# Optimization experiments

Hardware: AMD Instinct MI355X
Metric: run time of the kernel (lower is better)

Reference implementation:

```python
"""Hybrid streaming encoder trunk: DEPTH layers, one inference step serving two request groups with shared weights.

Each layer (pre-RMSNorm, plain residual adds):
  1. parallel head-group mixer: one combined input projection D_MODEL -> [B_gate | C_gate | V | U];
     group A (short gated conv, 512 channels): yA = B_gate * causal_dwconv3(C_gate * V)
     group B (S5 diagonal SSM, 32 groups x 16 channels, one 64-dim complex state per group):
        h_t = Abar h_{t-1} + Bbar u_t (lax.associative_scan), y = Re(C h) + D u, y = gelu(y) * sigmoid(gelu(y) W_glu)
     per-group RMSNorm, concat [yA | yB], one output projection.
  2. memory cross-attention (4 heads, head dim 256) into 256 memory tokens (K/V from RMSNorm(mem)).
  3. squared-ReLU MLP (hidden 4*D_MODEL).
Final RMSNorm.

Inputs:
  x_prompt (BATCH, SEQ, D_MODEL), x_sample (DEC_BATCH, DEC_SEQ, D_MODEL), mem_prompt (BATCH, 256, D_MODEL)
  state_conv   (DEPTH, DEC_BATCH, 2, 512)           last 2 conv-input rows (C_gate*V)
  state_ssm_re (DEPTH, DEC_BATCH, 32, 64)           real part of S5 state
  state_ssm_im (DEPTH, DEC_BATCH, 32, 64)           imaginary part of S5 state
  cache_mem_k  (DEPTH, DEC_BATCH, 256, 4, 256)      memory keys
  cache_mem_v  (DEPTH, DEC_BATCH, 256, 4, 256)      memory values
  followed by the per-layer stacked weights.
Output tuple:
  (y_prompt (BATCH, SEQ, D_MODEL),
   y_sample (DEC_BATCH, DEC_SEQ, D_MODEL),
   new_conv_prompt   (DEPTH, BATCH, 2, 512),
   new_ssm_re_prompt (DEPTH, BATCH, 32, 64),
   new_ssm_im_prompt (DEPTH, BATCH, 32, 64),
   new_mem_k_prompt  (DEPTH, BATCH, 256, 4, 256),
   new_mem_v_prompt  (DEPTH, BATCH, 256, 4, 256),
   new_conv_sample   (DEPTH, DEC_BATCH, 2, 512),
   new_ssm_re_sample (DEPTH, DEC_BATCH, 32, 64),
   new_ssm_im_sample (DEPTH, DEC_BATCH, 32, 64))
"""
import math
import jax, jax.numpy as jnp
from jax import lax

D_MODEL = 1024
BATCH = 32
SEQ = 2048
DEPTH = 2
DEC_BATCH = 16
DEC_SEQ = 64

MIX_WIDTH = D_MODEL
CONV_CH = MIX_WIDTH // 2
SSM_WIDTH = MIX_WIDTH - CONV_CH
CONV_K = 3
SSM_GROUP = 16
SSM_GROUPS = SSM_WIDTH // SSM_GROUP
SSM_STATE = 64
IN_PROJ_WIDTH = 3 * CONV_CH + SSM_WIDTH
N_MEM = 256
MEM_HEADS = 4
MEM_HEAD_DIM = D_MODEL // MEM_HEADS
D_FF = 4 * D_MODEL
EPS = 1e-6
DT_MIN = 1e-3
DT_MAX = 1e-1
A_RE_MAX = -1e-4


def _rmsnorm(x, g):
    x32 = x.astype(jnp.float32)
    inv = lax.rsqrt(jnp.mean(x32 * x32, axis=-1, keepdims=True) + EPS)
    return (x32 * inv * g.astype(jnp.float32)).astype(x.dtype)


def _short_conv(b_gate, c_gate, v, conv_state, conv_w):
    xin = c_gate * v
    s = xin.shape[1]
    xp = jnp.concatenate([conv_state.astype(xin.dtype), xin], axis=1)
    out = conv_w[0] * xp[:, 0:s]
    for k in range(1, CONV_K):
        out = out + conv_w[k] * xp[:, k:k + s]
    return b_gate * out, xp[:, -(CONV_K - 1):]


def _lin_combine(e1, e2):
    a1, b1 = e1
    a2, b2 = e2
    return (a1 * a2, a2 * b1 + b2)


def _s5(u, h0_re, h0_im, a_re, a_im, log_dt, b_re, b_im, c_re, c_im, d_skip, w_glu):
    f32 = jnp.float32
    bsz, s, _ = u.shape
    u32 = u.astype(f32).reshape(bsz, s, SSM_GROUPS, SSM_GROUP)
    lam = lax.complex(jnp.minimum(a_re.astype(f32), A_RE_MAX), a_im.astype(f32))
    dt = jnp.exp(log_dt.astype(f32))[:, None]
    a_bar = jnp.exp(lam * dt)
    b_mat = lax.complex(b_re.astype(f32), b_im.astype(f32))
    b_bar = ((a_bar - 1.0) / lam)[:, :, None] * b_mat
    bu = jnp.einsum('bsgh,gph->bsgp', u32.astype(jnp.complex64), b_bar)
    h0 = lax.complex(h0_re.astype(f32), h0_im.astype(f32))
    bu = bu.at[:, 0].add(a_bar * h0)
    a_el = jnp.broadcast_to(a_bar, (1, s) + a_bar.shape)
    _, h = lax.associative_scan(_lin_combine, (a_el, bu), axis=1)
    c_mat = lax.complex(c_re.astype(f32), c_im.astype(f32))
    y = jnp.real(jnp.einsum('bsgp,ghp->bsgh', h, c_mat)) + d_skip.astype(f32).reshape(SSM_GROUPS, SSM_GROUP) * u32
    y = jax.nn.gelu(y.reshape(bsz, s, SSM_WIDTH))
    y = y * jax.nn.sigmoid(y @ w_glu.astype(f32))
    h_last = h[:, -1]
    return (y.astype(u.dtype), jnp.real(h_last).astype(h0_re.dtype), jnp.imag(h_last).astype(h0_re.dtype))


def _mem_kv(mem, g_mem, w_k, w_v):
    b, m, _ = mem.shape
    mn = _rmsnorm(mem, g_mem)
    k = (mn @ w_k).reshape(b, m, MEM_HEADS, MEM_HEAD_DIM)
    v = (mn @ w_v).reshape(b, m, MEM_HEADS, MEM_HEAD_DIM)
    return k, v


def _mem_attend(xn, mem_k, mem_v, w_q, w_o):
    b, s, _ = xn.shape
    q = (xn @ w_q).reshape(b, s, MEM_HEADS, MEM_HEAD_DIM)
    scores = jnp.einsum('bshd,bmhd->bhsm', q, mem_k).astype(jnp.float32) / math.sqrt(MEM_HEAD_DIM)
    probs = jax.nn.softmax(scores, axis=-1).astype(xn.dtype)
    o = jnp.einsum('bhsm,bmhd->bshd', probs, mem_v).reshape(b, s, D_MODEL)
    return o @ w_o


def _layer(x, mem_k, mem_v, conv_state, h_re, h_im,
           g_mix, w_in, conv_w, a_re, a_im, log_dt, b_re, b_im, c_re, c_im, d_skip, w_glu,
           g_grp_a, g_grp_b, w_out, g_xattn, w_q, w_o, g_mlp, w_up, w_down):
    xn = _rmsnorm(x, g_mix)
    proj = xn @ w_in
    b_gate, c_gate, v, u = jnp.split(proj, [CONV_CH, 2 * CONV_CH, 3 * CONV_CH], axis=-1)
    y_a, new_conv = _short_conv(b_gate, c_gate, v, conv_state, conv_w)
    y_b, new_re, new_im = _s5(u, h_re, h_im, a_re, a_im, log_dt, b_re, b_im, c_re, c_im, d_skip, w_glu)
    y = jnp.concatenate([_rmsnorm(y_a, g_grp_a), _rmsnorm(y_b, g_grp_b)], axis=-1)
    x = x + y @ w_out
    x = x + _mem_attend(_rmsnorm(x, g_xattn), mem_k, mem_v, w_q, w_o)
    hdn = jnp.square(jax.nn.relu(_rmsnorm(x, g_mlp) @ w_up))
    x = x + hdn @ w_down
    return x, new_conv, new_re, new_im


def setup_inputs(seed: int = 0) -> dict:
    key = jax.random.key(seed)
    ks = jax.random.split(key, 40)
    f32 = jnp.float32

    def nrm(k, shape, fan_in):
        return jax.random.normal(k, shape, f32) * fan_in ** -0.5

    def gain(k, shape):
        return 1.0 + 0.02 * jax.random.normal(k, shape, f32)

    L, G, P, H = DEPTH, SSM_GROUPS, SSM_STATE, SSM_GROUP
    a_im_base = jnp.pi * jnp.arange(P, dtype=f32)
    return {
        "x_prompt": jax.random.normal(ks[0], (BATCH, SEQ, D_MODEL), f32),
        "x_sample": jax.random.normal(ks[1], (DEC_BATCH, DEC_SEQ, D_MODEL), f32),
        "mem_prompt": jax.random.normal(ks[2], (BATCH, N_MEM, D_MODEL), f32),
        "state_conv": jax.random.normal(ks[3], (L, DEC_BATCH, CONV_K - 1, CONV_CH), f32),
        "state_ssm_re": 0.5 * jax.random.normal(ks[4], (L, DEC_BATCH, G, P), f32),
        "state_ssm_im": 0.5 * jax.random.normal(ks[5], (L, DEC_BATCH, G, P), f32),
        "cache_mem_k": jax.random.normal(ks[6], (L, DEC_BATCH, N_MEM, MEM_HEADS, MEM_HEAD_DIM), f32),
        "cache_mem_v": jax.random.normal(ks[7], (L, DEC_BATCH, N_MEM, MEM_HEADS, MEM_HEAD_DIM), f32),
        "g_mix": gain(ks[8], (L, D_MODEL)),
        "w_in": nrm(ks[9], (L, D_MODEL, IN_PROJ_WIDTH), D_MODEL),
        "conv_w": nrm(ks[10], (L, CONV_K, CONV_CH), CONV_K),
        "ssm_a_re": -0.5 + 0.01 * jax.random.normal(ks[11], (L, G, P), f32),
        "ssm_a_im": a_im_base + 0.01 * jax.random.normal(ks[12], (L, G, P), f32),
        "ssm_log_dt": jax.random.uniform(ks[13], (L, G), f32, math.log(DT_MIN), math.log(DT_MAX)),
        "ssm_b_re": nrm(ks[14], (L, G, P, H), 2 * H),
        "ssm_b_im": nrm(ks[15], (L, G, P, H), 2 * H),
        "ssm_c_re": nrm(ks[16], (L, G, H, P), 2 * P),
        "ssm_c_im": nrm(ks[17], (L, G, H, P), 2 * P),
        "ssm_d": jax.random.normal(ks[18], (L, SSM_WIDTH), f32),
        "w_glu": nrm(ks[19], (L, SSM_WIDTH, SSM_WIDTH), SSM_WIDTH),
        "g_grp_a": gain(ks[20], (L, CONV_CH)),
        "g_grp_b": gain(ks[21], (L, SSM_WIDTH)),
        "w_out": nrm(ks[22], (L, MIX_WIDTH, D_MODEL), MIX_WIDTH),
        "g_xattn": gain(ks[23], (L, D_MODEL)),
        "g_mem": gain(ks[24], (L, D_MODEL)),
        "w_q": nrm(ks[25], (L, D_MODEL, D_MODEL), D_MODEL),
        "w_k": nrm(ks[26], (L, D_MODEL, D_MODEL), D_MODEL),
        "w_v": nrm(ks[27], (L, D_MODEL, D_MODEL), D_MODEL),
        "w_o": nrm(ks[28], (L, D_MODEL, D_MODEL), D_MODEL),
        "g_mlp": gain(ks[29], (L, D_MODEL)),
        "w_up": nrm(ks[30], (L, D_MODEL, D_FF), D_MODEL),
        "w_down": nrm(ks[31], (L, D_FF, D_MODEL), D_FF),
        "g_final": gain(ks[32], (D_MODEL,)),
    }


def reference(x_prompt, x_sample, mem_prompt, state_conv, state_ssm_re, state_ssm_im,
              cache_mem_k, cache_mem_v,
              g_mix, w_in, conv_w, ssm_a_re, ssm_a_im, ssm_log_dt, ssm_b_re, ssm_b_im,
              ssm_c_re, ssm_c_im, ssm_d, w_glu, g_grp_a, g_grp_b, w_out,
              g_xattn, g_mem, w_q, w_k, w_v, w_o, g_mlp, w_up, w_down, g_final):
    bp = x_prompt.shape[0]
    xp = x_prompt
    xs = x_sample
    conv_p, re_p, im_p, mk_p, mv_p = [], [], [], [], []
    conv_s, re_s, im_s = [], [], []
    zero_conv = jnp.zeros((bp, CONV_K - 1, CONV_CH), x_prompt.dtype)
    zero_h = jnp.zeros((bp, SSM_GROUPS, SSM_STATE), x_prompt.dtype)
    for l in range(DEPTH):
        lw = (g_mix[l], w_in[l], conv_w[l], ssm_a_re[l], ssm_a_im[l], ssm_log_dt[l],
              ssm_b_re[l], ssm_b_im[l], ssm_c_re[l], ssm_c_im[l], ssm_d[l], w_glu[l],
              g_grp_a[l], g_grp_b[l], w_out[l], g_xattn[l], w_q[l], w_o[l],
              g_mlp[l], w_up[l], w_down[l])
        mk, mv = _mem_kv(mem_prompt, g_mem[l], w_k[l], w_v[l])
        xp, c_new, r_new, i_new = _layer(xp, mk, mv, zero_conv, zero_h, zero_h, *lw)
        conv_p.append(c_new)
        re_p.append(r_new)
        im_p.append(i_new)
        mk_p.append(mk)
        mv_p.append(mv)
        xs, c_new, r_new, i_new = _layer(xs, cache_mem_k[l], cache_mem_v[l], state_conv[l],
                                         state_ssm_re[l], state_ssm_im[l], *lw)
        conv_s.append(c_new)
        re_s.append(r_new)
        im_s.append(i_new)
    y_prompt = _rmsnorm(xp, g_final)
    y_sample = _rmsnorm(xs, g_final)
    return (y_prompt, y_sample,
            jnp.stack(conv_p), jnp.stack(re_p), jnp.stack(im_p), jnp.stack(mk_p), jnp.stack(mv_p),
            jnp.stack(conv_s), jnp.stack(re_s), jnp.stack(im_s))
```

## Files before the change

### kernel.hip

```cpp
#include <hip/hip_runtime.h>
#include <hip/hip_cooperative_groups.h>
#include <cstdio>
#include <cstdint>
namespace cg = cooperative_groups;
#define NO_SMALL 1
#ifndef REP_PREP
#define REP_PREP 1
#endif
#ifndef REP_SCAN
#define REP_SCAN 1
#endif
#ifndef REP_ATTN
#define REP_ATTN 1
#endif
#ifndef REP_UP
#define REP_UP 1
#endif

#define LAS __attribute__((address_space(3)))
#define GAS __attribute__((address_space(1)))
typedef unsigned short bf16_t;
typedef short bf16x8 __attribute__((ext_vector_type(8)));
typedef short bf16x4 __attribute__((ext_vector_type(4)));
typedef float f32x2 __attribute__((ext_vector_type(2)));
// ... 515 lines not shown
        const float gsc = gain ? ((const GAS float*)gain)[kk] * gscale : gscale; scr[kk * 33 + (lane & 31)] = v * gsc; }
    LDS_WAIT();
    const int c = lane & 7;
#pragma unroll
    for (int j = 0; j < 4; ++j) { const int n = (lane >> 3) + 8 * j; const LAS float* s = scr + (8 * c) * 33 + n;
        u32x4 o; o.x = cvt_pk_bf16(s[0 * 33], s[1 * 33]); o.y = cvt_pk_bf16(s[2 * 33], s[3 * 33]); o.z = cvt_pk_bf16(s[4 * 33], s[5 * 33]); o.w = cvt_pk_bf16(s[6 * 33], s[7 * 33]);
        *(GAS u32x4*)(WT + (size_t)(dn0 + n) * ldt + dk0 + 8 * c) = o; }
    LDS_WAIT();
}
__device__ __forceinline__ float convert_row(const float* src, bf16_t* dst, int lane) {
    const GAS f32x4* xr = (const GAS f32x4*)src + lane; f32x4 v[4]; float s = 0.f;
#pragma unroll
    for (int j = 0; j < 4; ++j) { v[j] = xr[64 * j]; s += (v[j][0] * v[j][0] + v[j][1] * v[j][1]) + (v[j][2] * v[j][2] + v[j][3] * v[j][3]); }
    GAS u32x2* o = (GAS u32x2*)dst + lane;
#pragma unroll
    for (int j = 0; j < 4; ++j) { u32x2 w; w.x = cvt_pk_bf16(v[j][0], v[j][1]); w.y = cvt_pk_bf16(v[j][2], v[j][3]); o[64 * j] = w; }
    return wave_sum(s);
}
constexpr int PI_IN = 1024, PI_GLU = 128, PI_SQ = 512, PI_UP = 2048, PI_CV = 2048;
constexpr int PI_LAYER = PI_IN + PI_GLU + 5 * PI_SQ + 2 * PI_UP + PI_CV;

__device__ __forceinline__ void prep_phase(unsigned char* ws, LAS unsigned char* lds, int gw, int NGW, int wave, int lane) {
    const KTab in = ktab();
    LAS float* scr = (LAS float*)(lds + wave * 8704);
    for (int it = gw; it < DEPTH * PI_LAYER; it += NGW) {
        const int l = it / PI_LAYER; int r = it - l * PI_LAYER;
        unsigned char* wl = ws + WS_W + (size_t)l * W_LAYER;
        if (r < PI_IN) { const int kb = r >> 6, nb = r & 63;
            transpose_item(as_global(in[I_WIN]) + (size_t)l * D * 2048, 2048, 64 * kb, inproj_src_col(32 * nb), as_global(in[I_GMIX]) + l * D + 64 * kb, 1.0f, (bf16_t*)(wl + W_IN), D, 32 * nb, 64 * kb, scr, lane); continue; }
        r -= PI_IN;
        if (r < PI_GLU) { const int kb = r >> 4, nb = r & 15;
            transpose_item(as_global(in[I_WGLU]) + (size_t)l * CH * CH, CH, 64 * kb, 32 * nb, nullptr, 1.0f, (bf16_t*)(wl + W_GLU), CH, 32 * nb, 64 * kb, scr, lane); continue; }
        r -= PI_GLU;
        if (r < PI_SQ) { const int kb = r >> 5, nb = r & 31, dk0 = 64 * kb;
            const float* gn = dk0 < 512 ? as_global(in[I_GB]) + l * CH + dk0 : as_global(in[I_GA]) + l * CH + dk0 - 512;
            transpose_item(as_global(in[I_WOUT]) + (size_t)l * D * D, D, (dk0 + 512) & 1023, 32 * nb, gn, 1.0f, (bf16_t*)(wl + W_OUT), D, 32 * nb, dk0, scr, lane); continue; }
        r -= PI_SQ;
        if (r < PI_SQ) { const int kb = r >> 5, nb = r & 31;
            transpose_item(as_global(in[I_WQ]) + (size_t)l * D * D, D, 64 * kb, 32 * nb, as_global(in[I_GX]) + l * D + 64 * kb, 0.0625f, (bf16_t*)(wl + W_Q), D, 32 * nb, 64 * kb, scr, lane); continue; }
        r -= PI_SQ;
        if (r < PI_SQ) { const int kb = r >> 5, nb = r & 31;
            transpose_item(as_global(in[I_WK]) + (size_t)l * D * D, D, 64 * kb, 32 * nb, as_global(in[I_GMEM]) + l * D + 64 * kb, 1.0f, (bf16_t*)(wl + W_KV), D, 32 * nb, 64 * kb, scr, lane); continue; }
        r -= PI_SQ;
        if (r < PI_SQ) { const int kb = r >> 5, nb = r & 31;
            transpose_item(as_global(in[I_WV]) + (size_t)l * D * D, D, 64 * kb, 32 * nb, as_global(in[I_GMEM]) + l * D + 64 * kb, 1.0f, (bf16_t*)(wl + W_KV), D, 1024 + 32 * nb, 64 * kb, scr, lane); continue; }
        r -= PI_SQ;
        if (r < PI_SQ) { const int kb = r >> 5, nb = r & 31;
            transpose_item(as_global(in[I_WO]) + (size_t)l * D * D, D, 64 * kb, 32 * nb, nullptr, 1.0f, (bf16_t*)(wl + W_O), D, 32 * nb, 64 * kb, scr, lane); continue; }
        r -= PI_SQ;
        if (r < PI_UP) { const int kb = r >> 7, nb = r & 127;
            transpose_item(as_global(in[I_WUP]) + (size_t)l * D * DFF, DFF, 64 * kb, 32 * nb, as_global(in[I_GMLP]) + l * D + 64 * kb, 1.0f, (bf16_t*)(wl + W_UP), D, 32 * nb, 64 * kb, scr, lane); continue; }
        r -= PI_UP;
        if (r < PI_UP) { const int kb = r >> 5, nb = r & 31;
            transpose_item(as_global(in[I_WDOWN]) + (size_t)l * DFF * D, D, 64 * kb, 32 * nb, nullptr, 1.0f, (bf16_t*)(wl + W_DOWN), DFF, 32 * nb, 64 * kb, scr, lane); continue; }
        r -= PI_UP;
        { const int kb = r >> 5, nb = r & 31;
            transpose_item(as_global(in[I_CV]) + (size_t)l * TMS * D, D, 64 * kb, 32 * nb, nullptr, 1.0f, (bf16_t*)(ws + WS_VTC) + (size_t)l * D * TMS, TMS, 32 * nb, 64 * kb, scr, lane); }
    }
    float* ss0 = ss_arr(ws, 0); float* invm = invmem_arr(ws);
    for (int m0 = gw * 2; m0 < T; m0 += NGW * 2) {
        const float* src = m0 < TP ? as_global(in[I_XP]) + (size_t)m0 * D : as_global(in[I_XS]) + (size_t)(m0 - TP) * D;
        const GAS f32x4* xr = (const GAS f32x4*)src + lane; f32x4 v[8]; float s0 = 0.f, s1 = 0.f;
#pragma unroll
        for (int j = 0; j < 8; ++j) v[j] = xr[64 * j];
#pragma unroll
        for (int j = 0; j < 4; ++j) { s0 += (v[j][0] * v[j][0] + v[j][1] * v[j][1]) + (v[j][2] * v[j][2] + v[j][3] * v[j][3]);
            s1 += (v[4 + j][0] * v[4 + j][0] + v[4 + j][1] * v[4 + j][1]) + (v[4 + j][2] * v[4 + j][2] + v[4 + j][3] * v[4 + j][3]); }
        GAS u32x2* o = (GAS u32x2*)((bf16_t*)(ws + WS_XB) + (size_t)m0 * D) + lane;
#pragma unroll
        for (int j = 0; j < 8; ++j) { u32x2 w; w.x = cvt_pk_bf16(v[j][0], v[j][1]); w.y = cvt_pk_bf16(v[j][2], v[j][3]); o[64 * j] = w; }
        s0 = wave_sum(s0); s1 = wave_sum(s1);
        if (lane == 0) { ((GAS float*)ss0)[m0] = s0; ((GAS float*)ss0)[m0 + 1] = s1; }
    }
    for (int m = T + gw; m < T + TM + 2 * TMS; m += NGW) {
        if (m < T) { const float* src = m < TP ? as_global(in[I_XP]) + (size_t)m * D : as_global(in[I_XS]) + (size_t)(m - TP) * D;
            const float s = convert_row(src, (bf16_t*)(ws + WS_XB) + (size_t)m * D, lane); if (lane == 0) ((GAS float*)ss0)[m] = s; }
        else if (m < T + TM) { const int mm = m - T; const float s = convert_row(as_global(in[I_MEM]) + (size_t)mm * D, (bf16_t*)(ws + WS_MNB) + (size_t)mm * D, lane);
            if (lane == 0) ((GAS float*)invm)[mm] = rsqrtf(s * (1.0f / D) + EPS); }
        else { const int mm = m - T - TM; (void)convert_row(as_global(in[I_CK]) + (size_t)mm * D, (bf16_t*)(ws + WS_KC) + (size_t)mm * D, lane); }
    }
    {
        float* sm = (float*)(ws + WS_SMALL); const int gt = gw * 64 + lane, NT = NGW * 64;
#define SMCOPY(off, idx, n) for (int i = gt; i < (n); i += NT) ((GAS float*)sm)[(off) + i] = ((const GAS float*)in[idx])[i]
        SMCOPY(SM_ARE, I_ARE, 4096); SMCOPY(SM_AIM, I_AIM, 4096); SMCOPY(SM_LOGDT, I_LOGDT, 64); SMCOPY(SM_BRE, I_BRE, 65536); SMCOPY(SM_BIM, I_BIM, 65536);
        SMCOPY(SM_CRE, I_CRE, 65536); SMCOPY(SM_CIM, I_CIM, 65536); SMCOPY(SM_SD, I_SD, 1024); SMCOPY(SM_CONVW, I_CONVW, 3072); SMCOPY(SM_SCONV, I_SCONV, 32768);
        SMCOPY(SM_SRE, I_SRE, 65536); SMCOPY(SM_SIM, I_SIM, 65536); SMCOPY(SM_GFIN, I_GFIN, 1024);
#undef SMCOPY
    }
    { float* z = ss_arr(ws, 1); const size_t n = (size_t)8 * T; for (size_t i = (size_t)gw * 64 + lane; i < n; i += (size_t)NGW * 64) ((GAS float*)z)[i] = 0.f; }
}

__device__ __forceinline__ float gelu_tanh(float x) {
    const float u = 0.7978845608f * (x + 0.044715f * x * x * x);
    const float e = __expf(2.0f * u);
    const float th = 1.0f - 2.0f * __builtin_amdgcn_rcpf(e + 1.0f);
    return 0.5f * x * (1.0f + th);
}
__device__ __forceinline__ void sincos_small(float x, float& s, float& c) {
    const float q = rintf(x * 0.63661977236f);
    float r = fmaf(-q, 1.57079637050628662109375f, x); r = fmaf(-q, -4.37113900018624283e-8f, r);
    const float r2 = r * r;
    const float sp = r + r * r2 * (-1.0f / 6 + r2 * (1.0f / 120 + r2 * (-1.0f / 5040 + r2 * (1.0f / 362880))));
    const float cp = 1.0f + r2 * (-0.5f + r2 * (1.0f / 24 + r2 * (-1.0f / 720 + r2 * (1.0f / 40320 + r2 * (-1.0f / 3628800)))));
    const int qi = (int)q & 3;
    s = (qi == 0) ? sp : (qi == 1) ? cp : (qi == 2) ? -sp : -cp;
    c = (qi == 0) ? cp : (qi == 1) ? -sp : (qi == 2) ? -cp : sp;
}
constexpr int BU_STRIDE = 528, H_STRIDE = 272, SCAN_LDS_WAVE = 16 * BU_STRIDE + 16 * H_STRIDE;

__device__ __forceinline__ void scan_item(unsigned char* ws, float* out, int l, int item, LAS unsigned char* wl, int lane_in) {
    int lane = lane_in; asm volatile("" : "+v"(lane));
    const GAS float* sm = (const GAS float*)(ws + WS_SMALL);
    int b, g, row0, nblk; const bool prompt = item < NB * 32;
    if (prompt) { b = item >> 5; g = item & 31; row0 = b * SEQ; nblk = SEQ / 16; }
    else { const int i2 = item - NB * 32; b = i2 >> 5; g = i2 & 31; row0 = TP + b * DSEQ; nblk = DSEQ / 16; }
    const bf16_t* U = (const bf16_t*)(ws + WS_U); bf16_t* YG = (bf16_t*)(ws + WS_YG);
    const int lg = l * 32 + g, p = lane, t16 = lane & 15, q = lane >> 4;
    const float are = fminf(sm[SM_ARE + lg * 64 + p], -1e-4f), aim = sm[SM_AIM + lg * 64 + p];
    const float dt = expf(sm[SM_LOGDT + lg]);
    float sn, cs; sincos_small(aim * dt, sn, cs);
    const float mag = expf(are * dt), abr = mag * cs, abi = mag * sn;
    const float nr = abr - 1.0f, ni = abi, den = 1.0f / (are * are + aim * aim);
    const float c0 = (nr * are + ni * aim) * den, c1 = (ni * are - nr * aim) * den;
    bf16x8 af[8];
#pragma unroll
    for (int f = 0; f < 8; ++f) {
        const int i = 16 * f + t16, ps = i >> 1, cc = i & 1;
        const float k0 = __shfl(c0, ps), k1 = __shfl(c1, ps);
        u32x4 w = (u32x4){0u, 0u, 0u, 0u};
        if (q < 2) {
            const GAS f32x4* br = (const GAS f32x4*)(sm + SM_BRE + ((size_t)lg * 64 + ps) * 16 + 8 * q); const GAS f32x4* bi = (const GAS f32x4*)(sm + SM_BIM + ((size_t)lg * 64 + ps) * 16 + 8 * q);
            const f32x4 r0 = br[0], r1 = br[1], i0 = bi[0], i1 = bi[1];
            f32x4 v0, v1;
            if (cc == 0) { v0 = k0 * r0 - k1 * i0; v1 = k0 * r1 - k1 * i1; } else { v0 = k0 * i0 + k1 * r0; v1 = k0 * i1 + k1 * r1; }
            w.x = cvt_pk_bf16(v0[0], v0[1]); w.y = cvt_pk_bf16(v0[2], v0[3]); w.z = cvt_pk_bf16(v1[0], v1[1]); w.w = cvt_pk_bf16(v1[2], v1[3]);
        }
        af[f] = __builtin_bit_cast(bf16x8, w);
    }
    bf16x8 cf[4];
#pragma unroll
    for (int s = 0; s < 4; ++s) {
        const int p0 = 16 * s + 4 * q;
        const f32x4 cr = *(const GAS f32x4*)(sm + SM_CRE + ((size_t)lg * 16 + t16) * 64 + p0), ci = *(const GAS f32x4*)(sm + SM_CIM + ((size_t)lg * 16 + t16) * 64 + p0);
        u32x4 w; w.x = cvt_pk_bf16(cr[0], -ci[0]); w.y = cvt_pk_bf16(cr[1], -ci[1]); w.z = cvt_pk_bf16(cr[2], -ci[2]); w.w = cvt_pk_bf16(cr[3], -ci[3]);
        cf[s] = __builtin_bit_cast(bf16x8, w);
    }
    const f32x4 dsk = *(const GAS f32x4*)(sm + SM_SD + l * CH + g * 16 + 4 * q);
    float hre = 0.f, him = 0.f;
    if (!prompt) { hre = sm[SM_SRE + (((size_t)l * NDB + b) * 32 + g) * 64 + p]; him = sm[SM_SIM + (((size_t)l * NDB + b) * 32 + g) * 64 + p]; }
    LAS unsigned char* BU = wl; LAS unsigned char* HB = wl + 16 * BU_STRIDE;
    const char* ubase = (const char*)U + (size_t)row0 * CH * 2; char* ybase = (char*)YG + (size_t)row0 * CH * 2;
    const unsigned lo8 = (unsigned)((t16 * CH + g * 16 + 8 * (q & 1)) * 2), lo4 = (unsigned)((t16 * CH + g * 16 + 4 * q) * 2);
    constexpr size_t BSTEP = (size_t)16 * CH * 2;
    constexpr int PD = 6;
    u32x4 ubuf[PD]; u32x2 ebuf[PD];
#pragma unroll
    for (int j = 0; j < PD; ++j) { ubuf[j] = (u32x4){0u, 0u, 0u, 0u}; ebuf[j] = (u32x2){0u, 0u};
        if (j < nblk) { const char* un = ubase + (size_t)j * BSTEP; if (q < 2) ubuf[j] = *(const GAS u32x4*)(un + lo8); ebuf[j] = *(const GAS u32x2*)(un + lo4); } }
    for (int tb0 = 0; tb0 < nblk; tb0 += PD) {
#pragma unroll
        for (int j = 0; j < PD; ++j) {
            const int tb = tb0 + j;
            if (tb < nblk) {
                const u32x4 ubc = ubuf[j]; const u32x2 uec = ebuf[j];
                if (tb + PD < nblk) { const char* un = ubase + (size_t)(tb + PD) * BSTEP; if (q < 2) ubuf[j] = *(const GAS u32x4*)(un + lo8); ebuf[j] = *(const GAS u32x2*)(un + lo4); }
                const bf16x8 bfrag = __builtin_bit_cast(bf16x8, ubc);
#pragma unroll
                for (int f = 0; f < 8; ++f) {
                    const f32x4 r = __builtin_amdgcn_mfma_f32_16x16x32_bf16(af[f], bfrag, (f32x4){0.f, 0.f, 0.f, 0.f}, 0, 0, 0);
                    *(LAS f32x4*)(BU + t16 * BU_STRIDE + (16 * f + 4 * q) * 4) = r;
                }
                LDS_WAIT();
                f32x2 buv[16];
#pragma unroll
                for (int t = 0; t < 16; ++t) buv[t] = *(const LAS f32x2*)(BU + t * BU_STRIDE + p * 8);
#pragma unroll
                for (int t = 0; t < 16; ++t) {
                    const float nre = fmaf(abr, hre, fmaf(-abi, him, buv[t][0])), nim = fmaf(abr, him, fmaf(abi, hre, buv[t][1]));
                    hre = nre; him = nim;
                    *(LAS unsigned*)(HB + t * H_STRIDE + p * 4) = cvt_pk_bf16(hre, him);
                }
                LDS_WAIT();
                f32x4 y = (f32x4){0.f, 0.f, 0.f, 0.f};
#pragma unroll
                for (int s2 = 0; s2 < 4; ++s2) {
                    const bf16x8 hf = *(const LAS bf16x8*)(HB + t16 * H_STRIDE + (32 * s2 + 8 * q) * 2);
                    y = __builtin_amdgcn_mfma_f32_16x16x32_bf16(cf[s2], hf, y, 0, 0, 0);
                }
                const float u0 = bf_lo(uec.x), u1 = bf_hi(uec.x), u2 = bf_lo(uec.y), u3 = bf_hi(uec.y);
                const float g0 = gelu_tanh(y[0] + dsk[0] * u0), g1 = gelu_tanh(y[1] + dsk[1] * u1), g2 = gelu_tanh(y[2] + dsk[2] * u2), g3 = gelu_tanh(y[3] + dsk[3] * u3);
                u32x2 w; w.x = cvt_pk_bf16(g0, g1); w.y = cvt_pk_bf16(g2, g3);
                *(GAS u32x2*)(ybase + (size_t)tb * BSTEP + lo4) = w;
                LDS_WAIT();
            }
        }
    }
    GAS float* outg = (GAS float*)out;
    if (prompt) { outg[O_REP + (((size_t)l * NB + b) * 32 + g) * 64 + p] = hre; outg[O_IMP + (((size_t)l * NB + b) * 32 + g) * 64 + p] = him; }
    else { outg[O_RES + (((size_t)l * NDB + b) * 32 + g) * 64 + p] = hre; outg[O_IMS + (((size_t)l * NDB + b) * 32 + g) * 64 + p] = him; }
}
__device__ __forceinline__ void conv_run(unsigned char* ws, int l, int run, int lane_in) {
    int lane = lane_in; asm volatile("" : "+v"(lane));
    const GAS float* sm = (const GAS float*)(ws + WS_SMALL);
    const bf16_t* XIN = (const bf16_t*)(ws + WS_XIN); const bf16_t* BG = (const bf16_t*)(ws + WS_BG); bf16_t* YCAT = (bf16_t*)(ws + WS_YCAT);
    const int row0 = run * 64, c0 = lane * 8;
    f32x4 w0a, w0b, w1a, w1b, w2a, w2b;
    { const GAS float* cw = sm + SM_CONVW + (size_t)l * 3 * CH + c0; w0a = *(const GAS f32x4*)cw; w0b = *(const GAS f32x4*)(cw + 4); w1a = *(const GAS f32x4*)(cw + CH); w1b = *(const GAS f32x4*)(cw + CH + 4);
      w2a = *(const GAS f32x4*)(cw + 2 * CH); w2b = *(const GAS f32x4*)(cw + 2 * CH + 4); }
    f32x4 p2a, p2b, p1a, p1b;
    const bool seq_start = row0 < TP ? ((row0 & (SEQ - 1)) == 0) : true;
    if (!seq_start) { unpack8(*(const GAS u32x4*)(XIN + (size_t)(row0 - 2) * CH + c0), p2a, p2b); unpack8(*(const GAS u32x4*)(XIN + (size_t)(row0 - 1) * CH + c0), p1a, p1b); }
    else if (row0 < TP) { p2a = p2b = p1a = p1b = (f32x4){0.f, 0.f, 0.f, 0.f}; }
    else { const int b = (row0 - TP) >> 6; const GAS float* st = sm + SM_SCONV + ((size_t)(l * NDB + b) * 2) * CH + c0;
        p2a = *(const GAS f32x4*)st; p2b = *(const GAS f32x4*)(st + 4); p1a = *(const GAS f32x4*)(st + CH); p1b = *(const GAS f32x4*)(st + CH + 4); }
    for (int tb = 0; tb < 64; tb += 8) {
        u32x4 xr[8], br[8];
#pragma unroll
        for (int j = 0; j < 8; ++j) { const size_t o = (size_t)(row0 + tb + j) * CH + c0; xr[j] = *(const GAS u32x4*)(XIN + o); br[j] = *(const GAS u32x4*)(BG + o); }
#pragma unroll
        for (int j = 0; j < 8; ++j) {
            f32x4 xa, xb, ba, bb; unpack8(xr[j], xa, xb); unpack8(br[j], ba, bb);
            f32x4 ya = ba * (w0a * p2a + w1a * p1a + w2a * xa), yb = bb * (w0b * p2b + w1b * p1b + w2b * xb);
            float s = 0.f;
#pragma unroll
            for (int e = 0; e < 4; ++e) s += ya[e] * ya[e] + yb[e] * yb[e];
            s = wave_sum(s);
            const float inv = rsqrtf(s * (1.0f / CH) + EPS);
            store8_bf16(YCAT + (size_t)(row0 + tb + j) * D + 512 + c0, ya * inv, yb * inv);
            p2a = p1a; p2b = p1b; p1a = xa; p1b = xb;
        }
    }
}

constexpr int KST = 528, VST = 520;
__device__ __forceinline__ void attn_phase(unsigned char* ws, int l, LAS unsigned char* lds, int G, int bid) {
    int tid = threadIdx.x; asm volatile("" : "+v"(tid));
    const int wave = __builtin_amdgcn_readfirstlane(tid >> 6);
    const bf16_t* Q = (const bf16_t*)(ws + WS_Q); bf16_t* O = (bf16_t*)(ws + WS_O);
    const int NU = NB * 4 * 8 + NDB * 4;
    for (int u = bid; u < NU; u += G) {
        int qrow0, nq, ldv; const bf16_t* Kp; const bf16_t* Vp; int h;
        if (u < NB * 32) { const int b = u >> 5; h = (u >> 3) & 3; const int qt = u & 7; qrow0 = b * SEQ + qt * 256; nq = 256;
            Kp = (const bf16_t*)(ws + WS_KB) + (size_t)l * TM * D + (size_t)(b * NMEM) * D + h * 256; Vp = (const bf16_t*)(ws + WS_VT) + (size_t)l * D * TM + (size_t)(h * 256) * TM + b * NMEM; ldv = TM; }
        else { const int i = u - NB * 32, b = i >> 2; h = i & 3; qrow0 = TP + b * DSEQ; nq = DSEQ;
            Kp = (const bf16_t*)(ws + WS_KC) + (size_t)l * TMS * D + (size_t)(b * NMEM) * D + h * 256; Vp = (const bf16_t*)(ws + WS_VTC) + (size_t)l * D * TMS + (size_t)(h * 256) * TMS + b * NMEM; ldv = TMS; }
        const bool active = wave * 32 < nq;
        __syncthreads();
        int t2 = tid; asm volatile("" : "+v"(t2));
        {
            const int c = t2 & 31, rr = t2 >> 5; const unsigned off = (unsigned)((rr * D + c * 8) * 2); const char* kb = (const char*)Kp;
            LAS unsigned char* ld0 = lds + rr * KST + c * 16;
#pragma unroll
            for (int hb = 0; hb < 4; ++hb) {
                u32x4 v[4];
#pragma unroll
                for (int i = 0; i < 4; ++i) v[i] = *(const GAS u32x4*)(kb + (size_t)(16 * (hb * 4 + i)) * D * 2 + off);
#pragma unroll
                for (int i = 0; i < 4; ++i) *(LAS u32x4*)(ld0 + 16 * (hb * 4 + i) * KST) = v[i];
            }
        }
        bf16x8 qf[16];
        const int r32 = t2 & 31, hh = (t2 >> 5) & 1;
        const int qrow = qrow0 + wave * 32 + r32;
        if (active) {
#pragma unroll
            for (int ks = 0; ks < 16; ++ks) qf[ks] = *(const GAS bf16x8*)(Q + (size_t)qrow * D + h * 256 + 16 * ks + 8 * hh);
        } else {
#pragma unroll
            for (int ks = 0; ks < 16; ++ks) qf[ks] = (bf16x8){0, 0, 0, 0, 0, 0, 0, 0};
        }
        __syncthreads();
        constexpr int NQ = 4, MTQ = 8 / NQ;
        bf16x8 pf[16]; float qmax[NQ], qsum[NQ];
#pragma unroll
        for (int qi = 0; qi < NQ; ++qi) { qmax[qi] = 0.f; qsum[qi] = 1.f; }
        if (active) {
#pragma unroll
            for (int qi = 0; qi < NQ; ++qi) {
                f32x16 sc[MTQ];
#pragma unroll
                for (int mq = 0; mq < MTQ; ++mq)
#pragma unroll
                    for (int e = 0; e < 16; ++e) sc[mq][e] = 0.f;
#pragma unroll
                for (int ks = 0; ks < 16; ++ks)
#pragma unroll
                    for (int mq = 0; mq < MTQ; ++mq) {
                        const bf16x8 kf = *(const LAS bf16x8*)(lds + (32 * (qi * MTQ + mq) + r32) * KST + (16 * ks + 8 * hh) * 2);
                        sc[mq] = __builtin_amdgcn_mfma_f32_32x32x16_bf16(kf, qf[ks], sc[mq], 0, 0, 0);
                    }
                float mx = -3.0e38f;
#pragma unroll
                for (int mq = 0; mq < MTQ; ++mq)
#pragma unroll
                    for (int e = 0; e < 16; ++e) mx = fmaxf(mx, sc[mq][e]);
                mx = fmaxf(mx, __shfl_xor(mx, 32));
                float sum = 0.f;
#pragma unroll
                for (int mq = 0; mq < MTQ; ++mq) {
#pragma unroll
                    for (int e = 0; e < 16; ++e) { const float pe = __builtin_amdgcn_exp2f((sc[mq][e] - mx) * 1.44269504089f); sc[mq][e] = pe; sum += pe; }
#pragma unroll
                    for (int s2 = 0; s2 < 2; ++s2) {
                        u32x4 w; w.x = cvt_pk_bf16(sc[mq][8 * s2 + 0], sc[mq][8 * s2 + 1]); w.y = cvt_pk_bf16(sc[mq][8 * s2 + 2], sc[mq][8 * s2 + 3]);
                        w.z = cvt_pk_bf16(sc[mq][8 * s2 + 4], sc[mq][8 * s2 + 5]); w.w = cvt_pk_bf16(sc[mq][8 * s2 + 6], sc[mq][8 * s2 + 7]);
                        pf[2 * (qi * MTQ + mq) + s2] = __builtin_bit_cast(bf16x8, w);
                    }
                }
                sum += __shfl_xor(sum, 32);
                qmax[qi] = mx; qsum[qi] = sum;
                __builtin_amdgcn_sched_barrier(0);
            }
        } else {
#pragma unroll
            for (int i = 0; i < 16; ++i) pf[i] = (bf16x8){0, 0, 0, 0, 0, 0, 0, 0};
        }
        float fq_[NQ]; float rinv;
        { float M = qmax[0];
#pragma unroll
          for (int qi = 1; qi < NQ; ++qi) M = fmaxf(M, qmax[qi]);
          float tot = 0.f;
#pragma unroll
          for (int qi = 0; qi < NQ; ++qi) { fq_[qi] = __builtin_amdgcn_exp2f((qmax[qi] - M) * 1.44269504089f); tot += fq_[qi] * qsum[qi]; }
          rinv = 1.0f / tot;
#pragma unroll
          for (int qi = 0; qi < NQ; ++qi) fq_[qi] *= rinv; }
        __syncthreads();
        {
            const int c = t2 & 31, rr = t2 >> 5; const unsigned off = (unsigned)((rr * ldv + c * 8) * 2); const char* vb = (const char*)Vp;
            LAS unsigned char* ld0 = lds + rr * VST + c * 16;
#pragma unroll
            for (int hb = 0; hb < 4; ++hb) {
                u32x4 v[4];
#pragma unroll
                for (int i = 0; i < 4; ++i) v[i] = *(const GAS u32x4*)(vb + (size_t)(16 * (hb * 4 + i)) * ldv * 2 + off);
#pragma unroll
                for (int i = 0; i < 4; ++i) { LAS u32x2* d = (LAS u32x2*)(ld0 + 16 * (hb * 4 + i) * VST); d[0] = (u32x2){v[i].x, v[i].y}; d[1] = (u32x2){v[i].z, v[i].w}; }
            }
        }
        __syncthreads();
        if (active) {
#pragma unroll
            for (int dt = 0; dt < 8; ++dt) {
                f32x16 acc[NQ];
#pragma unroll
                for (int qi = 0; qi < NQ; ++qi)
#pragma unroll
                    for (int e = 0; e < 16; ++e) acc[qi][e] = 0.f;
#pragma unroll
// ... 312 lines not shown
```

Before: 4.907 ms.

## Software-pipeline S5 scan block loop, overlapping next Bu MFMA with recurrence

```diff
diff --git a/kernel.hip b/kernel.hip
--- a/kernel.hip
+++ b/kernel.hip
@@ -691,49 +691,96 @@
     const char* ubase = (const char*)U + (size_t)row0 * CH * 2; char* ybase = (char*)YG + (size_t)row0 * CH * 2;
     const unsigned lo8 = (unsigned)((t16 * CH + g * 16 + 8 * (q & 1)) * 2), lo4 = (unsigned)((t16 * CH + g * 16 + 4 * q) * 2);
     constexpr size_t BSTEP = (size_t)16 * CH * 2;
-    constexpr int PD = 6;
+    constexpr int PD = 4;
     u32x4 ubuf[PD]; u32x2 ebuf[PD];
-#pragma unroll
-    for (int j = 0; j < PD; ++j) { ubuf[j] = (u32x4){0u, 0u, 0u, 0u}; ebuf[j] = (u32x2){0u, 0u};
-        if (j < nblk) { const char* un = ubase + (size_t)j * BSTEP; if (q < 2) ubuf[j] = *(const GAS u32x4*)(un + lo8); ebuf[j] = *(const GAS u32x2*)(un + lo4); } }
-    for (int tb0 = 0; tb0 < nblk; tb0 += PD) {
-#pragma unroll
-        for (int j = 0; j < PD; ++j) {
+    const bool lowq = q < 2;
+#pragma unroll
+    for (int j = 0; j < PD; ++j) { const char* un = ubase + (size_t)j * BSTEP; ubuf[j] = *(const GAS u32x4*)(un + lo8); ebuf[j] = *(const GAS u32x2*)(un + lo4); }
+#define U_BFRAG(v) __builtin_bit_cast(bf16x8, (u32x4){lowq ? (v).x : 0u, lowq ? (v).y : 0u, lowq ? (v).z : 0u, lowq ? (v).w : 0u})
+    f32x2 buv[16];
+    {
+        const bf16x8 bfrag = U_BFRAG(ubuf[0]);
+#pragma unroll
+        for (int f = 0; f < 8; ++f) {
+            const f32x4 r = __builtin_amdgcn_mfma_f32_16x16x32_bf16(af[f], bfrag, (f32x4){0.f, 0.f, 0.f, 0.f}, 0, 0, 0);
+            *(LAS f32x4*)(BU + t16 * BU_STRIDE + (16 * f + 4 * q) * 4) = r;
+        }
+        LDS_WAIT();
+#pragma unroll
+        for (int t = 0; t < 16; ++t) buv[t] = *(const LAS f32x2*)(BU + t * BU_STRIDE + p * 8);
+    }
+    if (prompt) {
+        for (int tb0 = 0; tb0 < nblk; tb0 += 32) {
+#pragma unroll
+        for (int j = 0; j < 32; ++j) {
             const int tb = tb0 + j;
-            if (tb < nblk) {
-                const u32x4 ubc = ubuf[j]; const u32x2 uec = ebuf[j];
-                if (tb + PD < nblk) { const char* un = ubase + (size_t)(tb + PD) * BSTEP; if (q < 2) ubuf[j] = *(const GAS u32x4*)(un + lo8); ebuf[j] = *(const GAS u32x2*)(un + lo4); }
-                const bf16x8 bfrag = __builtin_bit_cast(bf16x8, ubc);
-#pragma unroll
-                for (int f = 0; f < 8; ++f) {
-                    const f32x4 r = __builtin_amdgcn_mfma_f32_16x16x32_bf16(af[f], bfrag, (f32x4){0.f, 0.f, 0.f, 0.f}, 0, 0, 0);
-                    *(LAS f32x4*)(BU + t16 * BU_STRIDE + (16 * f + 4 * q) * 4) = r;
-                }
-                LDS_WAIT();
-                f32x2 buv[16];
-#pragma unroll
-                for (int t = 0; t < 16; ++t) buv[t] = *(const LAS f32x2*)(BU + t * BU_STRIDE + p * 8);
-#pragma unroll
-                for (int t = 0; t < 16; ++t) {
-                    const float nre = fmaf(abr, hre, fmaf(-abi, him, buv[t][0])), nim = fmaf(abr, him, fmaf(abi, hre, buv[t][1]));
-                    hre = nre; him = nim;
-                    *(LAS unsigned*)(HB + t * H_STRIDE + p * 4) = cvt_pk_bf16(hre, him);
-                }
-                LDS_WAIT();
-                f32x4 y = (f32x4){0.f, 0.f, 0.f, 0.f};
-#pragma unroll
-                for (int s2 = 0; s2 < 4; ++s2) {
-                    const bf16x8 hf = *(const LAS bf16x8*)(HB + t16 * H_STRIDE + (32 * s2 + 8 * q) * 2);
-                    y = __builtin_amdgcn_mfma_f32_16x16x32_bf16(cf[s2], hf, y, 0, 0, 0);
-                }
-                const float u0 = bf_lo(uec.x), u1 = bf_hi(uec.x), u2 = bf_lo(uec.y), u3 = bf_hi(uec.y);
-                const float g0 = gelu_tanh(y[0] + dsk[0] * u0), g1 = gelu_tanh(y[1] + dsk[1] * u1), g2 = gelu_tanh(y[2] + dsk[2] * u2), g3 = gelu_tanh(y[3] + dsk[3] * u3);
-                u32x2 w; w.x = cvt_pk_bf16(g0, g1); w.y = cvt_pk_bf16(g2, g3);
-                *(GAS u32x2*)(ybase + (size_t)tb * BSTEP + lo4) = w;
-                LDS_WAIT();
-            }
-        }
-    }
+            const u32x2 uec = ebuf[j % PD];
+            const u32x4 ubn = ubuf[(j + 1) % PD];
+            { const int tbn = (tb + PD < nblk) ? tb + PD : nblk - 1; const char* un = ubase + (size_t)tbn * BSTEP; ubuf[j % PD] = *(const GAS u32x4*)(un + lo8); ebuf[j % PD] = *(const GAS u32x2*)(un + lo4); }
+            f32x4 rn[8];
+            { const bf16x8 bfrag = U_BFRAG(ubn);
+#pragma unroll
+              for (int f = 0; f < 8; ++f) rn[f] = __builtin_amdgcn_mfma_f32_16x16x32_bf16(af[f], bfrag, (f32x4){0.f, 0.f, 0.f, 0.f}, 0, 0, 0); }
+#pragma unroll
+            for (int t = 0; t < 16; ++t) {
+                const float nre = fmaf(abr, hre, fmaf(-abi, him, buv[t][0])), nim = fmaf(abr, him, fmaf(abi, hre, buv[t][1]));
+                hre = nre; him = nim;
+                *(LAS unsigned*)(HB + t * H_STRIDE + p * 4) = cvt_pk_bf16(hre, him);
+            }
+#pragma unroll
+            for (int f = 0; f < 8; ++f) *(LAS f32x4*)(BU + t16 * BU_STRIDE + (16 * f + 4 * q) * 4) = rn[f];
+            LDS_WAIT();
+            bf16x8 hf[4];
+#pragma unroll
+            for (int s2 = 0; s2 < 4; ++s2) hf[s2] = *(const LAS bf16x8*)(HB + t16 * H_STRIDE + (32 * s2 + 8 * q) * 2);
+#pragma unroll
+            for (int t = 0; t < 16; ++t) buv[t] = *(const LAS f32x2*)(BU + t * BU_STRIDE + p * 8);
+            f32x4 y = (f32x4){0.f, 0.f, 0.f, 0.f};
+#pragma unroll
+            for (int s2 = 0; s2 < 4; ++s2) y = __builtin_amdgcn_mfma_f32_16x16x32_bf16(cf[s2], hf[s2], y, 0, 0, 0);
+            const float u0 = bf_lo(uec.x), u1 = bf_hi(uec.x), u2 = bf_lo(uec.y), u3 = bf_hi(uec.y);
+            const float g0 = gelu_tanh(y[0] + dsk[0] * u0), g1 = gelu_tanh(y[1] + dsk[1] * u1), g2 = gelu_tanh(y[2] + dsk[2] * u2), g3 = gelu_tanh(y[3] + dsk[3] * u3);
+            u32x2 w; w.x = cvt_pk_bf16(g0, g1); w.y = cvt_pk_bf16(g2, g3);
+            *(GAS u32x2*)(ybase + (size_t)tb * BSTEP + lo4) = w;
+        }
+        }
+    } else {
+        for (int tb0 = 0; tb0 < nblk; tb0 += 4) {
+#pragma unroll
+        for (int j = 0; j < 4; ++j) {
+            const int tb = tb0 + j;
+            const u32x2 uec = ebuf[j % PD];
+            const u32x4 ubn = ubuf[(j + 1) % PD];
+            { const int tbn = (tb + PD < nblk) ? tb + PD : nblk - 1; const char* un = ubase + (size_t)tbn * BSTEP; ubuf[j % PD] = *(const GAS u32x4*)(un + lo8); ebuf[j % PD] = *(const GAS u32x2*)(un + lo4); }
+            f32x4 rn[8];
+            { const bf16x8 bfrag = U_BFRAG(ubn);
+#pragma unroll
+              for (int f = 0; f < 8; ++f) rn[f] = __builtin_amdgcn_mfma_f32_16x16x32_bf16(af[f], bfrag, (f32x4){0.f, 0.f, 0.f, 0.f}, 0, 0, 0); }
+#pragma unroll
+            for (int t = 0; t < 16; ++t) {
+                const float nre = fmaf(abr, hre, fmaf(-abi, him, buv[t][0])), nim = fmaf(abr, him, fmaf(abi, hre, buv[t][1]));
+                hre = nre; him = nim;
+                *(LAS unsigned*)(HB + t * H_STRIDE + p * 4) = cvt_pk_bf16(hre, him);
+            }
+#pragma unroll
+            for (int f = 0; f < 8; ++f) *(LAS f32x4*)(BU + t16 * BU_STRIDE + (16 * f + 4 * q) * 4) = rn[f];
+            LDS_WAIT();
+            bf16x8 hf[4];
+#pragma unroll
+            for (int s2 = 0; s2 < 4; ++s2) hf[s2] = *(const LAS bf16x8*)(HB + t16 * H_STRIDE + (32 * s2 + 8 * q) * 2);
+#pragma unroll
+            for (int t = 0; t < 16; ++t) buv[t] = *(const LAS f32x2*)(BU + t * BU_STRIDE + p * 8);
+            f32x4 y = (f32x4){0.f, 0.f, 0.f, 0.f};
+#pragma unroll
+            for (int s2 = 0; s2 < 4; ++s2) y = __builtin_amdgcn_mfma_f32_16x16x32_bf16(cf[s2], hf[s2], y, 0, 0, 0);
+            const float u0 = bf_lo(uec.x), u1 = bf_hi(uec.x), u2 = bf_lo(uec.y), u3 = bf_hi(uec.y);
+            const float g0 = gelu_tanh(y[0] + dsk[0] * u0), g1 = gelu_tanh(y[1] + dsk[1] * u1), g2 = gelu_tanh(y[2] + dsk[2] * u2), g3 = gelu_tanh(y[3] + dsk[3] * u3);
+            u32x2 w; w.x = cvt_pk_bf16(g0, g1); w.y = cvt_pk_bf16(g2, g3);
+            *(GAS u32x2*)(ybase + (size_t)tb * BSTEP + lo4) = w;
+        }
+        }
+    }
+#undef U_BFRAG
     GAS float* outg = (GAS float*)out;
     if (prompt) { outg[O_REP + (((size_t)l * NB + b) * 32 + g) * 64 + p] = hre; outg[O_IMP + (((size_t)l * NB + b) * 32 + g) * 64 + p] = him; }
     else { outg[O_RES + (((size_t)l * NDB + b) * 32 + g) * 64 + p] = hre; outg[O_IMS + (((size_t)l * NDB + b) * 32 + g) * 64 + p] = him; }
```

Result: no change. 4.864 ms (-0.9%).
